# Kernel tuning notes

Measured on AMD Instinct MI355X. Metric: run time of the kernel, lower is better.

The kernel has to match this reference:

```python
import math
import jax, jax.numpy as jnp
from jax import lax
import numpy as np

D_MODEL = 1024
BATCH = 2
SEQ = 8192
DEPTH = 4

D_MIX = 2 * D_MODEL
D_BRANCH = D_MIX // 4
CONV_W = 4
EPS = 1e-6

LRU_HEADS = 8
LRU_HDIM = D_BRANCH // LRU_HEADS
LRU_C = 8.0
S5_GROUP = 16
S5_GROUPS = D_BRANCH // S5_GROUP
S5_STATE = 64
GLA_HEADS = 4
GLA_DK = D_BRANCH // 2
GLA_HK = GLA_DK // GLA_HEADS
GLA_HV = D_BRANCH // GLA_HEADS
GLA_RANK = 16
GLA_TAU = 16.0
GLA_CHUNK = 64
SSD_HDIM = 64
SSD_HEADS = D_BRANCH // SSD_HDIM
SSD_GROUPS = 2
SSD_HPG = SSD_HEADS // SSD_GROUPS
SSD_STATE = 128
SSD_CHUNK = 64
SSD_CONV_DIM = D_BRANCH + 2 * SSD_GROUPS * SSD_STATE

IN_SIZES = (
    D_BRANCH, D_BRANCH,
    D_BRANCH, D_BRANCH,
    GLA_DK, GLA_DK, D_BRANCH, D_BRANCH, GLA_RANK,
    D_BRANCH, SSD_CONV_DIM, SSD_HEADS,
)
D_IN = sum(IN_SIZES)


F32 = jnp.float32


def rmsnorm(x, w):
    xf = x.astype(F32)
    y = xf * lax.rsqrt(jnp.mean(xf * xf, axis=-1, keepdims=True) + EPS)
    return (y * w.astype(F32)).astype(x.dtype)


def causal_dwconv(x, w, b):
    c = x.shape[-1]
    y = lax.conv_general_dilated(x, w[:, None, :].astype(x.dtype), window_strides=(1,),
                                 padding=[(CONV_W - 1, 0)],
                                 dimension_numbers=("NWC", "WIO", "NWC"),
                                 feature_group_count=c)
    return y + b.astype(x.dtype)


def _linear_combine(e1, e2):
    a1, b1 = e1
    a2, b2 = e2
    return a1 * a2, a2 * b1 + b2


def _complex_linear_combine(e1, e2):
    a1r, a1i, b1r, b1i = e1
    a2r, a2i, b2r, b2i = e2
    return (a2r * a1r - a2i * a1i, a2r * a1i + a2i * a1r,
            a2r * b1r - a2i * b1i + b2r, a2r * b1i + a2i * b1r + b2i)


def rglru_mixer(xa, za, conv_w, conv_b, w_r, b_r, w_i, b_i, lru_l):
    bsz, s, _ = xa.shape
    u = causal_dwconv(xa, conv_w, conv_b).astype(F32)
    uh = u.reshape(bsz, s, LRU_HEADS, LRU_HDIM)
    r = jax.nn.sigmoid(jnp.einsum("bshi,hij->bshj", uh, w_r.astype(F32)).reshape(bsz, s, D_BRANCH) + b_r.astype(F32))
    i = jax.nn.sigmoid(jnp.einsum("bshi,hij->bshj", uh, w_i.astype(F32)).reshape(bsz, s, D_BRANCH) + b_i.astype(F32))
    log_a = -LRU_C * r * jax.nn.softplus(-lru_l.astype(F32))
    a = jnp.exp(log_a)
    mult = jnp.sqrt(-jnp.expm1(2.0 * log_a))
    _, h = lax.associative_scan(_linear_combine, (a, mult * i * u), axis=1)
    return h * jax.nn.silu(za.astype(F32))


def s5_mixer(ub, zb, lam_re, lam_im, log_dt, b_re, b_im, c_re, c_im, d_skip, glu_w, glu_b):
    bsz, s, _ = ub.shape
    u = ub.astype(F32)
    ug = u.reshape(bsz, s, S5_GROUPS, S5_GROUP)
    lr = lam_re.astype(F32)
    li = lam_im.astype(F32)
    dt = jnp.exp(log_dt.astype(F32))[:, None]
    mag = jnp.exp(lr * dt)
    ab_re = mag * jnp.cos(li * dt)
    ab_im = mag * jnp.sin(li * dt)
    den = lr * lr + li * li
    nr = ab_re - 1.0
    coef_re = (nr * lr + ab_im * li) / den
    coef_im = (ab_im * lr - nr * li) / den
    br = b_re.astype(F32)
    bi = b_im.astype(F32)
    bb_re = coef_re[..., None] * br - coef_im[..., None] * bi
    bb_im = coef_re[..., None] * bi + coef_im[..., None] * br
    bu_re = jnp.einsum("bsgp,gnp->bsgn", ug, bb_re)
    bu_im = jnp.einsum("bsgp,gnp->bsgn", ug, bb_im)
    a_re = jnp.broadcast_to(ab_re, bu_re.shape)
    a_im = jnp.broadcast_to(ab_im, bu_re.shape)
    _, _, st_re, st_im = lax.associative_scan(_complex_linear_combine, (a_re, a_im, bu_re, bu_im), axis=1)
    y = (jnp.einsum("bsgn,gpn->bsgp", st_re, c_re.astype(F32))
         - jnp.einsum("bsgn,gpn->bsgp", st_im, c_im.astype(F32)))
    y = y.reshape(bsz, s, D_BRANCH) + d_skip.astype(F32) * u
    y = jax.nn.gelu(y)
    y = y * jax.nn.sigmoid(y @ glu_w.astype(F32) + glu_b.astype(F32))
    return y * jax.nn.silu(zb.astype(F32))


def gla_mixer(q, k, v, zc, g_low, w_gate, b_gate, norm_w):
    bsz, s, _ = q.shape
    nc = s // GLA_CHUNK
    shp = (bsz, nc, GLA_CHUNK, GLA_HEADS, -1)
    q = q.astype(F32).reshape(shp) * (GLA_HK ** -0.5)
    k = k.astype(F32).reshape(shp)
    v = v.astype(F32).reshape(shp)
    logits = g_low.astype(F32) @ w_gate.astype(F32) + b_gate.astype(F32)
    g = (jax.nn.log_sigmoid(logits) / GLA_TAU).reshape(shp)
    gc = jnp.cumsum(g, axis=2)
    g_last = gc[:, :, -1:]
    q_dec = q * jnp.exp(gc)
    k_inv = k * jnp.exp(-gc)
    k_end = k * jnp.exp(g_last - gc)
    mask = jnp.tril(jnp.ones((GLA_CHUNK, GLA_CHUNK), dtype=bool))
    scores = jnp.where(mask, jnp.einsum("bnihd,bnjhd->bnhij", q_dec, k_inv), 0.0)
    o_intra = jnp.einsum("bnhij,bnjhe->bnihe", scores, v)
    chunk_kv = jnp.einsum("bnjhd,bnjhe->bnhde", k_end, v)
    decay = jnp.exp(g_last[:, :, 0])

    def step(state, inp):
        dec, kv = inp
        return dec[..., None] * state + kv, state

    init = jnp.zeros((bsz, GLA_HEADS, GLA_HK, GLA_HV), F32)
    _, prev = lax.scan(step, init, (jnp.moveaxis(decay, 1, 0), jnp.moveaxis(chunk_kv, 1, 0)))
    prev = jnp.moveaxis(prev, 0, 1)
    o = o_intra + jnp.einsum("bnihd,bnhde->bnihe", q_dec, prev)
    o = o * lax.rsqrt(jnp.mean(o * o, axis=-1, keepdims=True) + EPS) * norm_w.astype(F32)
    o = o.reshape(bsz, s, D_BRANCH)
    return o * jax.nn.silu(zc.astype(F32))


def ssd_mixer(zd, xbc, dt_raw, conv_w, conv_b, dt_bias, a_log, d_skip, norm_w):
    bsz, s, _ = zd.shape
    nc = s // SSD_CHUNK
    xbc = jax.nn.silu(causal_dwconv(xbc, conv_w, conv_b).astype(F32))
    xs, bm, cm = jnp.split(xbc, [D_BRANCH, D_BRANCH + SSD_GROUPS * SSD_STATE], axis=-1)
    x = xs.reshape(bsz, nc, SSD_CHUNK, SSD_GROUPS, SSD_HPG, SSD_HDIM)
    bm = bm.reshape(bsz, nc, SSD_CHUNK, SSD_GROUPS, SSD_STATE)
    cm = cm.reshape(bsz, nc, SSD_CHUNK, SSD_GROUPS, SSD_STATE)
    dt = jax.nn.softplus(dt_raw.astype(F32) + dt_bias.astype(F32))
    a = -jnp.exp(a_log.astype(F32))
    dt_t = jnp.moveaxis((dt).reshape(bsz, nc, SSD_CHUNK, SSD_GROUPS, SSD_HPG), 2, -1)
    a_cum = jnp.cumsum(jnp.moveaxis((dt * a).reshape(bsz, nc, SSD_CHUNK, SSD_GROUPS, SSD_HPG), 2, -1), axis=-1)
    mask = jnp.tril(jnp.ones((SSD_CHUNK, SSD_CHUNK), dtype=bool))
    diff = a_cum[..., :, None] - a_cum[..., None, :]
    seg = jnp.where(mask, jnp.exp(jnp.where(mask, diff, 0.0)), 0.0)
    cb = jnp.einsum("bnigs,bnjgs->bngij", cm, bm)
    m = cb[:, :, :, None] * seg * dt_t[..., None, :]
    y_diag = jnp.einsum("bnghij,bnjghp->bnighp", m, x)
    decay_end = jnp.exp(a_cum[..., -1:] - a_cum) * dt_t
    states = jnp.einsum("bnjgs,bnghj,bnjghp->bnghps", bm, decay_end, x)
    chunk_decay = jnp.exp(a_cum[..., -1])

    def step(state, inp):
        dec, st = inp
        return dec[..., None, None] * state + st, state

    init = jnp.zeros((bsz, SSD_GROUPS, SSD_HPG, SSD_HDIM, SSD_STATE), F32)
    _, prev = lax.scan(step, init, (jnp.moveaxis(chunk_decay, 1, 0), jnp.moveaxis(states, 1, 0)))
    prev = jnp.moveaxis(prev, 0, 1)
    y_off = jnp.einsum("bnigs,bnghps,bnghi->bnighp", cm, prev, jnp.exp(a_cum))
    y = y_diag + y_off + d_skip.astype(F32).reshape(SSD_GROUPS, SSD_HPG)[:, :, None] * x
    y = y.reshape(bsz, s, D_BRANCH) * jax.nn.silu(zd.astype(F32))
    y = y * lax.rsqrt(jnp.mean(y * y, axis=-1, keepdims=True) + EPS) * norm_w.astype(F32)
    return y


def setup_inputs(seed: int = 0) -> dict:
    key = jax.random.key(seed)
    ks = jax.random.split(key, 40)
    nrm = lambda k, shape, scale: jax.random.normal(k, shape, F32) * scale
    uni = lambda k, shape, lo, hi: jax.random.uniform(k, shape, F32, lo, hi)
    L = DEPTH
    x = jax.random.normal(ks[0], (BATCH, SEQ, D_MODEL), F32)
    norm_w = 1.0 + nrm(ks[1], (L, D_MODEL), 0.02)
    w_in = nrm(ks[2], (L, D_MODEL, D_IN), D_MODEL ** -0.5)
    lru_conv_w = nrm(ks[3], (L, CONV_W, D_BRANCH), CONV_W ** -0.5)
    lru_conv_b = nrm(ks[4], (L, D_BRANCH), 0.02)
    lru_w_r = nrm(ks[5], (L, LRU_HEADS, LRU_HDIM, LRU_HDIM), LRU_HDIM ** -0.5)
    lru_b_r = nrm(ks[6], (L, D_BRANCH), 0.02)
    lru_w_i = nrm(ks[7], (L, LRU_HEADS, LRU_HDIM, LRU_HDIM), LRU_HDIM ** -0.5)
    lru_b_i = nrm(ks[8], (L, D_BRANCH), 0.02)
    p = uni(ks[9], (L, D_BRANCH), 0.9, 0.999) ** (1.0 / LRU_C)
    lru_l = jnp.log(p) - jnp.log1p(-p)
    n_idx = jnp.arange(S5_STATE, dtype=F32)
    s5_lam_re = -0.5 + nrm(ks[10], (L, S5_GROUPS, S5_STATE), 0.01)
    s5_lam_im = math.pi * n_idx + nrm(ks[11], (L, S5_GROUPS, S5_STATE), 0.01)
    s5_log_dt = uni(ks[12], (L, S5_GROUPS), math.log(1e-3), math.log(1e-1))
    s5_b_re = nrm(ks[13], (L, S5_GROUPS, S5_STATE, S5_GROUP), (2.0 * S5_GROUP) ** -0.5)
    s5_b_im = nrm(ks[14], (L, S5_GROUPS, S5_STATE, S5_GROUP), (2.0 * S5_GROUP) ** -0.5)
    s5_c_re = nrm(ks[15], (L, S5_GROUPS, S5_GROUP, S5_STATE), (2.0 * S5_STATE) ** -0.5)
    s5_c_im = nrm(ks[16], (L, S5_GROUPS, S5_GROUP, S5_STATE), (2.0 * S5_STATE) ** -0.5)
    s5_d = nrm(ks[17], (L, D_BRANCH), 1.0)
    s5_glu_w = nrm(ks[18], (L, D_BRANCH, D_BRANCH), D_BRANCH ** -0.5)
    s5_glu_b = nrm(ks[19], (L, D_BRANCH), 0.02)
    gla_w_gate = nrm(ks[20], (L, GLA_RANK, GLA_DK), GLA_RANK ** -0.5)
    gla_b_gate = nrm(ks[21], (L, GLA_DK), 0.1)
    gla_norm_w = 1.0 + nrm(ks[22], (L, GLA_HV), 0.02)
    ssd_conv_w = nrm(ks[23], (L, CONV_W, SSD_CONV_DIM), CONV_W ** -0.5)
    ssd_conv_b = nrm(ks[24], (L, SSD_CONV_DIM), 0.02)
    dt0 = jnp.exp(uni(ks[25], (L, SSD_HEADS), math.log(1e-3), math.log(1e-1)))
    ssd_dt_bias = dt0 + jnp.log(-jnp.expm1(-dt0))
    ssd_a_log = jnp.log(uni(ks[26], (L, SSD_HEADS), 1.0, 16.0))
    ssd_d = 1.0 + nrm(ks[27], (L, SSD_HEADS), 0.1)
    ssd_norm_w = 1.0 + nrm(ks[28], (L, D_BRANCH), 0.02)
# ... rest of the reference not shown
```

## Files before the change

### kernel.hip

```cpp
#include <hip/hip_runtime.h>
#include <hip/hip_cooperative_groups.h>
#include <cstdio>
#include <cstdint>
namespace cg = cooperative_groups;

#ifndef DBG_MASK
#define DBG_MASK 0xFFF
#endif
#ifndef PROBE_DUP
#define PROBE_DUP 0
#endif
#ifndef PROBE_MIX
#define PROBE_MIX 0
#endif
#ifndef MK_PER_PHASE
#define MK_PER_PHASE 0
#endif

namespace pg8 {
#define PG8_LAS __attribute__((address_space(3)))
typedef unsigned short bf16_t;
typedef short bf16x8 __attribute__((ext_vector_type(8)));
typedef float f32x4 __attribute__((ext_vector_type(4)));
typedef unsigned u32x4 __attribute__((ext_vector_type(4)));
// ... 18 lines not shown
    }
};

__device__ __forceinline__ unsigned cvt_pk_bf16(float lo, float hi) { unsigned r; asm volatile("v_cvt_pk_bf16_f32 %0, %1, %2" : "=v"(r) : "v"(lo), "v"(hi)); return r; }

struct EpiProj {
    static constexpr bool PERM = true;
    bf16_t* P; float* EX; const float* rowss; int pj;
    __device__ __forceinline__ void operator()(const f32x4 (&acc)[2][2][4][2], const Unit& u, int wr, int wc, int fr, int fq) const {
        const int row0 = u.pm * BM + wr * 64 + fr;
#pragma unroll
        for (int ai = 0; ai < 2; ++ai)
#pragma unroll
            for (int m = 0; m < 4; ++m) {
                const int row = row0 + ai * HALF + m * 16;
                const f32x4* pp = (const f32x4*)(rowss + (size_t)row * 16); const f32x4 p0 = pp[0], p1 = pp[1], p2 = pp[2], p3 = pp[3];
                const float rsum = (((p0[0] + p0[1]) + (p0[2] + p0[3])) + ((p1[0] + p1[1]) + (p1[2] + p1[3]))) + (((p2[0] + p2[1]) + (p2[2] + p2[3])) + ((p3[0] + p3[1]) + (p3[2] + p3[3])));
                const float rstd = 1.0f / sqrtf(rsum * (1.0f / 1024.0f) + 1e-6f);
                if (u.pn < 20) {
                    bf16_t* rowp = P + (size_t)row * pj + u.pn * BM + wc * 32 + 8 * fq;
#pragma unroll
                    for (int bj = 0; bj < 2; ++bj) { const f32x4 v0 = acc[ai][bj][m][0] * rstd, v1 = acc[ai][bj][m][1] * rstd;
                        u32x4 w; w.x = cvt_pk_bf16(v0[0], v0[1]); w.y = cvt_pk_bf16(v0[2], v0[3]); w.z = cvt_pk_bf16(v1[0], v1[1]); w.w = cvt_pk_bf16(v1[2], v1[3]);
                        *(u32x4*)(rowp + bj * HALF) = w; }
                } else if (wc == 0) {
                    float* ep = EX + (size_t)row * 32 + 8 * fq;
                    *(f32x4*)(ep) = acc[ai][0][m][0] * rstd; *(f32x4*)(ep + 4) = acc[ai][0][m][1] * rstd;
                }
            }
    }
};
struct EpiOut {
    static constexpr bool PERM = false;
    const float* Xin; float* Xout; bf16_t* XB; float* rowss_next;
    __device__ __forceinline__ void operator()(const f32x4 (&acc)[2][2][4][2], const Unit& u, int wr, int wc, int fr, int fq) const {
        const int row0 = u.pm * BM + wr * 64 + fr, col0 = u.pn * BM + wc * 32 + 4 * fq;
#pragma unroll
        for (int ai = 0; ai < 2; ++ai)
#pragma unroll
            for (int m = 0; m < 4; ++m) {
                const int row = row0 + ai * HALF + m * 16; float ss = 0.f;
#pragma unroll
                for (int bj = 0; bj < 2; ++bj)
#pragma unroll
                    for (int n = 0; n < 2; ++n) { const size_t off = (size_t)row * 1024 + col0 + bj * HALF + n * 16;
                        const f32x4 xo = *(const f32x4*)(Xin + off); const f32x4 xn = xo + acc[ai][bj][m][n];
                        *(f32x4*)(Xout + off) = xn; u32x2 w; w.x = cvt_pk_bf16(xn[0], xn[1]); w.y = cvt_pk_bf16(xn[2], xn[3]); *(u32x2*)(XB + off) = w;
                        ss += (xn[0] * xn[0] + xn[1] * xn[1]) + (xn[2] * xn[2] + xn[3] * xn[3]); }
                ss += __shfl_xor(ss, 16); ss += __shfl_xor(ss, 32);
                if (fq == 0) rowss_next[(size_t)row * 16 + u.pn * 4 + wc] = ss;
            }
    }
};

__device__ __forceinline__ int opaque_tid() { int t = threadIdx.x; asm volatile("" : "+v"(t)); return t; }
template <class Epi, class Sched, bool ALIGN_EPI = false, bool SP2 = false>
__device__ __forceinline__ void gemm_phase(PG8_LAS unsigned char* lds, const Gemm g, const Sched& S, const Epi& E) {
    const int tid = opaque_tid(), wid = __builtin_amdgcn_readfirstlane(tid >> 6), lane = tid & 63, wr = wid >> 2, wc = wid & 3, fr = lane & 15, fq = lane >> 4;
    const int K = g.K, nt = K / BK, lda = g.lda;
    unsigned voffA[2], voffB[2];
#pragma unroll
    for (int i = 0; i < 2; ++i) { int R, C; stage_rc(tid * 16 + i * 8192, R, C); const int Rb = Epi::PERM ? ((R & ~31) + perm32(R & 31)) : R;
        voffA[i] = (unsigned)(R * lda + C) * 2u; voffB[i] = (unsigned)(Rb * K + C) * 2u; }
    const size_t kstep = (size_t)(BK * 2);
    const size_t segB = (size_t)g.segcols * 2;
    const size_t hstepA = (size_t)HALF * lda * 2, hstepB = (size_t)HALF * K * 2;
    const size_t tstepA = 2 * hstepA, tstepB = 2 * hstepB;
    const unsigned ldsw = (unsigned)wid * 1024u;
    const int aoff = lds_byte(wr * 64 + fr, fq * 8), boff = lds_byte(wc * 32 + fr, fq * 8);
#define PG8_KA(t) ((size_t)((t) >> 3) * segB + (size_t)((t) & 7) * kstep)
#define PG8_SA(b, h) (((b) * 2 + (h)) * HTB)
#define PG8_SB(b, h) ((4 + (b) * 2 + (h)) * HTB)
#define PG8_STAGE(bufoff, gbase, voff) do { _Pragma("unroll") for (int _i = 0; _i < 2; ++_i) \
        __builtin_amdgcn_global_load_lds((const unsigned*)((const char*)(gbase) + (voff)[_i]), (PG8_LAS unsigned*)(lds + (bufoff) + ldsw + _i * 8192), 16, 0, 0); } while (0)
#define PG8_LDA(dst, b, h) do { _Pragma("unroll") for (int m = 0; m < 4; ++m) _Pragma("unroll") for (int k = 0; k < 2; ++k) dst[m][k] = *(const PG8_LAS bf16x8*)(lds + PG8_SA(b, h) + aoff + m * 2048 + k * 1024); } while (0)
#define PG8_LDB(dst, b, h) do { _Pragma("unroll") for (int n = 0; n < 2; ++n) _Pragma("unroll") for (int k = 0; k < 2; ++k) dst[n][k] = *(const PG8_LAS bf16x8*)(lds + PG8_SB(b, h) + boff + n * 2048 + k * 1024); } while (0)
#define PG8_MMA(ai, bj, At, Bt) do { __builtin_amdgcn_s_setprio(1); _Pragma("unroll") for (int m = 0; m < 4; ++m) _Pragma("unroll") for (int n = 0; n < 2; ++n) _Pragma("unroll") for (int k = 0; k < 2; ++k) \
        acc[ai][bj][m][n] = __builtin_amdgcn_mfma_f32_16x16x32_bf16(Bt[n][k], At[m][k], acc[ai][bj][m][n], 0, 0, 0); __builtin_amdgcn_s_setprio(0); } while (0)
#define PG8_WAIT_V(n) asm volatile("s_waitcnt vmcnt(" #n ")" ::: "memory")
#define PG8_WAIT_L(n) asm volatile("s_waitcnt lgkmcnt(" #n ")" ::: "memory")
#define PG8_BAR __builtin_amdgcn_s_barrier()
#define PG8_SCHED __builtin_amdgcn_sched_barrier(0)
    Unit cur, nxt; int ui = 0;
// ... 92 lines not shown
constexpr int NWAVES = 8, NTHR = 512;
constexpr int DM = 1024, BATCH = 2, SEQ = 8192, DEPTH = 4, T = BATCH * SEQ;
constexpr int DIN = 5144, PJ = 5120, NPAD = 5152, NCHUNK = T / 64, CPB = SEQ / 64;
constexpr float EPS = 1e-6f;
constexpr int A_Z = 0, A_X = 512, C_Q = 1024, B_Z = 1280, B_U = 1792, C_K = 2304, C_Z = 2560, C_V = 3072, D_CM = 3584, D_Z = 3840, D_XS = 4352, D_BM = 4864;
constexpr int O_AX = 0, O_AZ = 512, O_BU = 1024, O_BZ = 1536, O_CQ = 2048, O_CK = 2304, O_CV = 2560, O_CZ = 3072, O_CG = 3584, O_DZ = 3600, O_DXBC = 4112, O_DDT = 5136;
__host__ __device__ __forceinline__ int orig_col(int j) {
    if (j < 512) return O_AZ + j;
    if (j < 1024) return O_AX + (j - 512);
    if (j < 1280) return O_CQ + (j - 1024);
    if (j < 1792) return O_BZ + (j - 1280);
    if (j < 2304) return O_BU + (j - 1792);
    if (j < 2560) return O_CK + (j - 2304);
    if (j < 3072) return O_CZ + (j - 2560);
    if (j < 3584) return O_CV + (j - 3072);
    if (j < 3840) return O_DXBC + 768 + (j - 3584);
    if (j < 4352) return O_DZ + (j - 3840);
    if (j < 4864) return O_DXBC + (j - 4352);
    if (j < 5120) return O_DXBC + 512 + (j - 4864);
    if (j < 5136) return O_CG + (j - 5120);
    if (j < 5144) return O_DDT + (j - 5136);
    return -1;
}
constexpr size_t MiB = 1u << 20;
constexpr size_t WS_CTL = 0, CTL_ZERO_BYTES = 1 * MiB;
constexpr size_t CTL_ROWSS = 512 * 1024;
constexpr size_t WS_WIN = 1 * MiB;
constexpr size_t WS_WOUT = 43 * MiB;
constexpr size_t WS_S5T = 59 * MiB;
constexpr size_t WS_PROJ = 75 * MiB;
constexpr size_t WS_EX = 235 * MiB;
constexpr size_t WS_GLA = 237 * MiB;
constexpr size_t WS_SSD = 253 * MiB;
constexpr size_t WS_XB = WS_SSD;
constexpr size_t WS_S5ST = 285 * MiB;
constexpr size_t WS_LRUE = 289 * MiB;
constexpr size_t WS_LRUH = 290 * MiB;
constexpr size_t WS_GDEC = 291 * MiB;
constexpr size_t WS_SDEC = 292 * MiB;
constexpr size_t WS_PART = 293 * MiB;
constexpr size_t WS_GLUT = 298 * MiB;
constexpr size_t WS_LRW = 300 * MiB;
constexpr size_t WS_END = 301 * MiB;
constexpr size_t S5T_AB = 0;
constexpr size_t S5T_A64 = 16384;
constexpr size_t S5T_BC = 65536;
constexpr size_t S5T_CC = 196608;
constexpr size_t S5T_PW = 327680;
constexpr size_t S5T_KT = 1048576;
constexpr size_t S5T_LAYER = 4 * MiB;

constexpr int LDS_BYTES = 155648;

#define GAS __attribute__((address_space(1)))
#define LAS __attribute__((address_space(3)))
typedef unsigned short bf16;
typedef unsigned v4u __attribute__((ext_vector_type(4)));
typedef float f32x4 __attribute__((ext_vector_type(4)));

__device__ __forceinline__ unsigned f2bf(float f) { unsigned u = __builtin_bit_cast(unsigned, f); return (u + 0x7fffu + ((u >> 16) & 1u)) >> 16; }
__device__ __forceinline__ unsigned pk2(float lo, float hi) { return f2bf(lo) | (f2bf(hi) << 16); }
__device__ __forceinline__ float bf2f(unsigned h) { return __builtin_bit_cast(float, (h & 0xffffu) << 16); }
__device__ __forceinline__ float bflo(unsigned w) { return __builtin_bit_cast(float, w << 16); }
__device__ __forceinline__ float bfhi(unsigned w) { return __builtin_bit_cast(float, w & 0xffff0000u); }
__device__ __forceinline__ float fexp(float x) { return __builtin_amdgcn_exp2f(x * 1.4426950408889634f); }
__device__ __forceinline__ float frcp(float x) { return __builtin_amdgcn_rcpf(x); }
__device__ __forceinline__ float sigm(float x) { return frcp(1.0f + fexp(-x)); }
// ... 83 lines not shown
              for (int n = 0; n < 16; ++n) { const f32x2 pw = pp[n]; t += cbr[n] * pw.x - cbi[n] * pw.y; }
              s[i] += t; } }
      bf16* KT = (bf16*)(tb + S5T_KT);
#pragma unroll
      for (int i = 0; i < 16; ++i) KT[((size_t)(g * 64 + dh * 32 + dq * 16 + i) * 16 + p) * 16 + q] = (bf16)f2bf(s[i]); }
    __syncthreads();
}

__device__ __forceinline__ void p0_prologue(const Args& a, LAS unsigned char* lds, int vcu, int G) {
    const int tid = opaque_tid(), lane = tid & 63, wave = __builtin_amdgcn_readfirstlane(tid >> 6);
    for (int item = vcu; item < DEPTH * 64; item += G) p0_s5_tables(a, lds, item);
    for (int idx = vcu * NTHR + tid; idx < DEPTH * 2 * 8 * 64 * 64; idx += G * NTHR) { const int i = idx & 63, j = (idx >> 6) & 63, h = (idx >> 12) & 7, gate = (idx >> 15) & 1, l = idx >> 16;
        ((bf16*)(a.ws + WS_LRW))[idx] = (bf16)f2bf(a.in[gate ? I_LWI : I_LWR][((size_t)(l * 8 + h) * 64 + i) * 64 + j]); }
    LAS float* scr = (LAS float*)(lds + wave * 16384);
    const int gw = vcu * NWAVES + wave, NGW = G * NWAVES;
    for (int it = gw; it < DEPTH * 128; it += NGW) { const int l = it >> 7;
        p0_transpose_item<false>(a.in[I_SGW] + (size_t)l * 512 * 512, 512, 512, 16, nullptr, (bf16*)(a.ws + WS_GLUT) + (size_t)l * 512 * 512, scr, it & 127, lane); }
    constexpr int I_IN = (DM / 64) * (NPAD / 32), I_OUT = (2048 / 64) * (DM / 32);
    for (int it = gw; it < DEPTH * (I_IN + I_OUT); it += NGW) {
        const int l = it / (I_IN + I_OUT); int r = it % (I_IN + I_OUT);
        if (r < I_IN) p0_transpose_item<true>(a.in[I_WIN] + (size_t)l * DM * DIN, DM, DIN, NPAD / 32, a.in[I_NORMW] + l * DM, (bf16*)(a.ws + WS_WIN) + (size_t)l * NPAD * DM, scr, r, lane);
        else p0_transpose_item<false>(a.in[I_WOUT] + (size_t)l * 2048 * DM, 2048, DM, DM / 32, nullptr, (bf16*)(a.ws + WS_WOUT) + (size_t)l * DM * 2048, scr, r - I_IN, lane);
    }
    float* rowss0 = (float*)(a.ws + WS_PART);
    for (int m0 = gw; m0 < T; m0 += 4 * NGW) {
        f32x4 v[4][4];
#pragma unroll
        for (int r = 0; r < 4; ++r)
#pragma unroll
            for (int j = 0; j < 4; ++j) v[r][j] = ((const GAS f32x4*)(a.in[I_X] + (size_t)(m0 + r * NGW) * DM) + lane)[64 * j];
        PIN_MEM();
#pragma unroll
        for (int r = 0; r < 4; ++r) { const int m = m0 + r * NGW; float s = 0.f;
            GAS unsigned long long* o8 = (GAS unsigned long long*)((bf16*)(a.ws + WS_XB) + (size_t)m * DM) + lane;
#pragma unroll
            for (int j = 0; j < 4; ++j) { const f32x4 x = v[r][j]; s += (x.x * x.x + x.y * x.y) + (x.z * x.z + x.w * x.w);
                o8[64 * j] = (unsigned long long)pk2(x.x, x.y) | ((unsigned long long)pk2(x.z, x.w) << 32); }
            s = wave_sum(s); if (lane < 16) rowss0[(size_t)m * 16 + lane] = lane == 0 ? s : 0.f; }
    }
}

__device__ __forceinline__ void ex_chunk(const Args& a, int l, int c) {
    const int tid = opaque_tid(), lane = tid & 63, w = __builtin_amdgcn_readfirstlane(tid >> 6), l15 = lane & 15, lq = lane >> 4;
    const int nt = w & 1, tt = w >> 1, t = c * 64 + 16 * tt + l15;
    const bf16* wp = (const bf16*)(a.ws + WS_WIN) + ((size_t)l * NPAD + PJ + 16 * nt + l15) * DM + 8 * lq;
    const bf16* xp = (const bf16*)(a.ws + WS_XB) + (size_t)t * DM + 8 * lq;
    const float* rs = (const float*)(a.ws + WS_PART) + (size_t)l * T * 16 + (size_t)t * 16;
    const f32x4 p0 = *(const GAS f32x4*)(rs), p1 = *(const GAS f32x4*)(rs + 4), p2 = *(const GAS f32x4*)(rs + 8), p3 = *(const GAS f32x4*)(rs + 12);
    f32x4 acc = (f32x4){0.f, 0.f, 0.f, 0.f};
#pragma unroll 1
    for (int kb = 0; kb < 4; ++kb) { bf16x8 xf[8], yf[8];
#pragma unroll
        for (int k8 = 0; k8 < 8; ++k8) { xf[k8] = *(const GAS bf16x8*)(wp + 32 * (kb * 8 + k8)); yf[k8] = *(const GAS bf16x8*)(xp + 32 * (kb * 8 + k8)); }
        PIN_MEM();
#pragma unroll
        for (int k8 = 0; k8 < 8; ++k8) acc = mfma32(xf[k8], yf[k8], acc); }
    const float rsum = (((p0[0] + p0[1]) + (p0[2] + p0[3])) + ((p1[0] + p1[1]) + (p1[2] + p1[3]))) + (((p2[0] + p2[1]) + (p2[2] + p2[3])) + ((p3[0] + p3[1]) + (p3[2] + p3[3])));
    const float rstd = frsq(rsum * (1.0f / 1024.0f) + EPS);
    *(GAS f32x4*)((float*)(a.ws + WS_EX) + (size_t)t * 32 + 16 * nt + 4 * lq) = acc * rstd;
}

template <int CTRL> __device__ __forceinline__ float dppf(float old, float v) { return __builtin_bit_cast(float, __builtin_amdgcn_update_dpp(__builtin_bit_cast(int, old), __builtin_bit_cast(int, v), CTRL, 0xF, 0xF, false)); }
#define LRU_SCAN_STEP(CTRL) do { const float Ap = dppf<CTRL>(1.0f, A[mt]), Bp = dppf<CTRL>(0.0f, B[mt]); B[mt] = A[mt] * Bp + B[mt]; A[mt] = A[mt] * Ap; } while (0)
__device__ __forceinline__ void lru_chunk(const Args& a, int l, int c, bool fin, LAS unsigned char* lds, bool dry = false, bool conv_only = false) {
    const int tid = opaque_tid(), lane = tid & 63, h = __builtin_amdgcn_readfirstlane(tid >> 6), l15 = lane & 15, lq = lane >> 4;
    const int t0 = c * 64; const bool hp = (c % CPB) != 0;
    bf16* PR = (bf16*)(a.ws + WS_PROJ);
    bf16x8 yf[4][2];
#pragma unroll
    for (int ks = 0; ks < 2; ++ks) {
        const int i0 = h * 64 + 32 * ks + 8 * lq; float cw[4][8], cb[8];
#pragma unroll
        for (int v = 0; v < 4; ++v) { const f32x4 w0 = *(const GAS f32x4*)(a.in[I_LCW] + (size_t)(l * 4 + v) * 512 + i0), w1 = *(const GAS f32x4*)(a.in[I_LCW] + (size_t)(l * 4 + v) * 512 + i0 + 4);
            cw[v][0] = w0[0]; cw[v][1] = w0[1]; cw[v][2] = w0[2]; cw[v][3] = w0[3]; cw[v][4] = w1[0]; cw[v][5] = w1[1]; cw[v][6] = w1[2]; cw[v][7] = w1[3]; }
        { const f32x4 b0 = *(const GAS f32x4*)(a.in[I_LCB] + l * 512 + i0), b1 = *(const GAS f32x4*)(a.in[I_LCB] + l * 512 + i0 + 4);
          cb[0] = b0[0]; cb[1] = b0[1]; cb[2] = b0[2]; cb[3] = b0[3]; cb[4] = b1[0]; cb[5] = b1[1]; cb[6] = b1[2]; cb[7] = b1[3]; }
#pragma unroll
        for (int mt = 0; mt < 4; ++mt) { const int t = 16 * mt + l15; float u[8];
#pragma unroll
// ... 47 lines not shown
#pragma unroll
            for (int mt = 0; mt < 4; ++mt) { const float rg = sigm(ar[mt][r] + br4[r]), ig = sigm(ai[mt][r] + bi4[r]); const float la = -8.0f * rg * sp;
                A[mt] = fexp(la); B[mt] = fsqrt(neg_expm1(2.0f * la)) * ig * au[mt][r]; }
#pragma unroll
            for (int mt = 0; mt < 4; ++mt) { LRU_SCAN_STEP(0x111); LRU_SCAN_STEP(0x112); LRU_SCAN_STEP(0x114); LRU_SCAN_STEP(0x118); }
            float Ac = 1.0f, Bc = 0.0f;
#pragma unroll
            for (int mt = 0; mt < 4; ++mt) { B[mt] = A[mt] * Bc + B[mt]; A[mt] = A[mt] * Ac; Ac = __shfl(A[mt], (lane & 48) | 15); Bc = __shfl(B[mt], (lane & 48) | 15); }
            if (fin) {
#pragma unroll
                for (int mt = 0; mt < 4; ++mt) hv[mt][r] = B[mt] + A[mt] * hin4[r];
            } else if (l15 == 15) { float* E = (float*)(a.ws + WS_LRUE) + ((size_t)c * 512 + ch0 + r) * 2; E[0] = A[3]; E[1] = B[3]; }
        }
        if (fin) {
#pragma unroll
            for (int mt = 0; mt < 4; ++mt) { GAS v2u* zp = (GAS v2u*)(PR + (size_t)(t0 + 16 * mt + l15) * PJ + A_Z + ch0); const v2u zv = czv[mt];
                v2u o; o.x = pk2(hv[mt][0] * silu(bflo(zv.x)), hv[mt][1] * silu(bfhi(zv.x))); o.y = pk2(hv[mt][2] * silu(bflo(zv.y)), hv[mt][3] * silu(bfhi(zv.y))); if (dry) asm volatile("" :: "v"(o.x), "v"(o.y)); else *zp = o; }
        }
#pragma unroll
        for (int ks = 0; ks < 2; ++ks) { cxr[ks] = nxr[ks]; cxi[ks] = nxi[ks]; }
        br4 = nbr; bi4 = nbi; ll4 = nll;
    }
#undef LRU_LOADS
}

constexpr int UBP = 520;
__device__ __forceinline__ void s5_local(const Args& a, int l, int c) {
    const int tid = opaque_tid(), lane = tid & 63, w = __builtin_amdgcn_readfirstlane(tid >> 6), l15 = lane & 15, lq = lane >> 4;
    const int t0 = c * 64;
    const bf16* PR = (const bf16*)(a.ws + WS_PROJ);
    const unsigned char* tb = a.ws + WS_S5T + (size_t)l * S5T_LAYER;
    const bf16* BC = (const bf16*)(tb + S5T_BC); const f32x2* PW = (const f32x2*)(tb + S5T_PW);
    f32x2* ST = (f32x2*)(a.ws + WS_S5ST) + (size_t)c * 2048;
#pragma unroll 1
    for (int k = 0; k < 4; ++k) {
        const int g = 4 * w + k; bf16x4 yf[4], xr[4], xi[4]; f32x2 wb[4][4], st[4][4];
#pragma unroll
        for (int nt = 0; nt < 4; ++nt) yf[nt] = *(const GAS bf16x4*)(PR + (size_t)(t0 + 16 * nt + l15) * PJ + B_U + g * 16 + 4 * lq);
#pragma unroll
        for (int mt = 0; mt < 4; ++mt) { xr[mt] = *(const GAS bf16x4*)(BC + ((size_t)g * 128 + 16 * mt + l15) * 16 + 4 * lq); xi[mt] = *(const GAS bf16x4*)(BC + ((size_t)g * 128 + 64 + 16 * mt + l15) * 16 + 4 * lq);
#pragma unroll
            for (int r = 0; r < 4; ++r) { const int n = 16 * mt + 4 * lq + r; wb[mt][r] = PW[(g * 64 + n) * 17 + (15 - l15)]; st[mt][r] = PW[(g * 64 + n) * 17 + 16]; } }
        PIN_MEM();
#pragma unroll
        for (int mt = 0; mt < 4; ++mt) {
            f32x4 ar[4], ai[4];
#pragma unroll
            for (int nt = 0; nt < 4; ++nt) { ar[nt] = mfma16(xr[mt], yf[nt], (f32x4){0.f, 0.f, 0.f, 0.f}); ai[nt] = mfma16(xi[mt], yf[nt], (f32x4){0.f, 0.f, 0.f, 0.f}); }
#pragma unroll
            for (int r = 0; r < 4; ++r) {
                const int n = 16 * mt + 4 * lq + r; const f32x2 s16 = st[mt][r];
                float er = 0.f, ei = 0.f, wr = wb[mt][r].x, wi = wb[mt][r].y;
#pragma unroll
                for (int nt = 3; nt >= 0; --nt) { const float br = ar[nt][r], bi = ai[nt][r]; er += wr * br - wi * bi; ei += wr * bi + wi * br;
                    const float nwr = wr * s16.x - wi * s16.y, nwi = wr * s16.y + wi * s16.x; wr = nwr; wi = nwi; }
#pragma unroll
                for (int o = 1; o < 16; o <<= 1) { er += __shfl_xor(er, o); ei += __shfl_xor(ei, o); }
                if (l15 == 0) { const f32x2 v = {er, ei}; ST[g * 64 + n] = v; }
            }
        }
    }
}
__device__ __forceinline__ void s5_out(const Args& a, int l, int c, LAS unsigned char* lds, bool dry = false) {
    const int tid = opaque_tid(), lane = tid & 63, w = __builtin_amdgcn_readfirstlane(tid >> 6), l15 = lane & 15, lq = lane >> 4;
    const int t0 = c * 64;
    LAS bf16* ub = (LAS bf16*)lds;
    bf16* PR = (bf16*)(a.ws + WS_PROJ);
    { v4u ut[8];
#pragma unroll
      for (int i = 0; i < 8; ++i) { const int idx = tid + NTHR * i, row = idx >> 6, c8 = idx & 63; ut[i] = *(const GAS v4u*)(PR + (size_t)(t0 + row) * PJ + B_U + c8 * 8); }
      PIN_MEM();
      for (int idx = tid; idx < 16 * 65; idx += NTHR) { const int row = idx / 65, c8 = idx % 65; *(LAS v4u*)(ub + row * UBP + c8 * 8) = (v4u){0u, 0u, 0u, 0u}; }
#pragma unroll
      for (int i = 0; i < 8; ++i) { const int idx = tid + NTHR * i, row = idx >> 6, c8 = idx & 63; *(LAS v4u*)(ub + (16 + row) * UBP + c8 * 8) = ut[i]; } }
    __syncthreads();
    const unsigned char* tb = a.ws + WS_S5T + (size_t)l * S5T_LAYER;
    const bf16* KT = (const bf16*)(tb + S5T_KT); const bf16* CC = (const bf16*)(tb + S5T_CC); const f32x2* PW = (const f32x2*)(tb + S5T_PW);
    const f32x2* ST = (const f32x2*)(a.ws + WS_S5ST) + (size_t)c * 2048;
#define S5_KLOAD(dst, kb) do { _Pragma("unroll") for (int k8 = 0; k8 < 8; ++k8) dst[k8] = *(const GAS bf16x8*)(kp + (size_t)(2 * ((kb) * 8 + k8)) * 256); } while (0)
#define S5_KMMA(src, kb) do { _Pragma("unroll") for (int k8 = 0; k8 < 8; ++k8) { _Pragma("unroll") for (int it = (kb); it < 4; ++it) { \
        const bf16x8 yf = *(const LAS bf16x8*)(up + (16 * it - 2 * ((kb) * 8 + k8)) * UBP); acc[it] = mfma32(src[k8], yf, acc[it]); } } } while (0)
#pragma unroll 1
    for (int k = 0; k < 4; ++k) {
        const int g = 4 * w + k; f32x4 acc[4];
#pragma unroll
        for (int it = 0; it < 4; ++it) acc[it] = (f32x4){0.f, 0.f, 0.f, 0.f};
        const bf16* kp = KT + ((size_t)(g * 64 + (lq >> 1)) * 16 + l15) * 16 + 8 * (lq & 1);
        const LAS bf16* up = ub + (16 + l15 - (lq >> 1)) * UBP + g * 16 + 8 * (lq & 1);
        bf16x8 ka[8], kc[8];
        S5_KLOAD(ka, 0); S5_KLOAD(kc, 1); PIN_MEM();
        S5_KMMA(ka, 0);
// ... 367 lines not shown
            __syncthreads();
        } else if (j < 200) {
            const int e2 = (j - 192) * NTHR + tid, b = e2 >> 11, gn = e2 & 2047;
            const float* A64 = (const float*)(a.ws + WS_S5T + (size_t)l * S5T_LAYER + S5T_A64); const float ar = A64[gn * 2], ai = A64[gn * 2 + 1];
            f32x2* p = (f32x2*)(a.ws + WS_S5ST) + (size_t)b * CPB * 2048 + gn; float sr = 0.f, si = 0.f;
#pragma unroll 1
            for (int n0 = 0; n0 < CPB; n0 += 32) { f32x2 ev[32];
#pragma unroll
                for (int q = 0; q < 32; ++q) ev[q] = p[(size_t)(n0 + q) * 2048];
                asm volatile("s_waitcnt vmcnt(0)" ::: "memory");
#pragma unroll
                for (int q = 0; q < 32; ++q) { const f32x2 o = {sr, si}; p[(size_t)(n0 + q) * 2048] = o; const float nr = ar * sr - ai * si + ev[q].x, ni = ar * si + ai * sr + ev[q].y; sr = nr; si = ni; } }
        } else {
            const int e2 = (j - 200) * NTHR + tid, b = e2 >> 9, ch = e2 & 511;
            const f32x2* E = (const f32x2*)(a.ws + WS_LRUE) + (size_t)b * CPB * 512 + ch; float* H = (float*)(a.ws + WS_LRUH) + (size_t)b * CPB * 512 + ch; float hs = 0.f;
#pragma unroll 1
            for (int n0 = 0; n0 < CPB; n0 += 32) { f32x2 ev[32];
#pragma unroll
                for (int q = 0; q < 32; ++q) ev[q] = E[(size_t)(n0 + q) * 512];
#pragma unroll
                for (int q = 0; q < 32; ++q) { H[(size_t)(n0 + q) * 512] = hs; hs = ev[q].x * hs + ev[q].y; } }
        }
    }
}

__device__ __forceinline__ void final_norm(const Args& a, int vcu, int G) {
    const int tid = opaque_tid(), lane = tid & 63, wave = tid >> 6; const int gw = vcu * NWAVES + wave, NGW = G * NWAVES;
    const float* rowss = (const float*)(a.ws + WS_PART) + (size_t)DEPTH * T * 16;
    for (int m = gw; m < T; m += NGW) {
        float rsum = 0.f;
#pragma unroll
        for (int q = 0; q < 16; ++q) rsum += rowss[(size_t)m * 16 + q];
        const float rstd = 1.0f / sqrtf(rsum * (1.0f / 1024.0f) + EPS);
        GAS f32x4* xr = (GAS f32x4*)(a.out + (size_t)m * DM) + lane; const GAS f32x4* wr = (const GAS f32x4*)(a.in[I_NFW]) + lane;
#pragma unroll
        for (int j = 0; j < 4; ++j) { f32x4 v = xr[64 * j]; const f32x4 w = wr[64 * j]; v = v * rstd * w; xr[64 * j] = v; }
    }
}

#define XB_TMO      128
#define XB_XCNT(j)  (256  + 64 * (j))
#define XB_XSUB(j)  (1280 + 64 * (j))
#define XB_XGEN(j)  (2304 + 64 * (j))
#define XB_TOP      3328
#define XB_TOPGEN   3392
#define XCD_BAR_WORDS 3456
#define XB_SPIN_CAP (1u << 22)
__device__ __forceinline__ unsigned xb_ld(unsigned* p)              { return __hip_atomic_load(p, __ATOMIC_RELAXED, __HIP_MEMORY_SCOPE_AGENT); }
__device__ __forceinline__ unsigned xb_add(unsigned* p, unsigned v) { return __hip_atomic_fetch_add(p, v, __ATOMIC_RELAXED, __HIP_MEMORY_SCOPE_AGENT); }
__device__ __forceinline__ unsigned xb_xcc_id() { return (unsigned)__builtin_amdgcn_s_getreg((3 << 11) | 20) & 0xFu; }
#define XB_SPIN(cond, bar) do { unsigned _sp = 0; while (cond) { __builtin_amdgcn_s_sleep(1); \
    if ((++_sp & 255u) == 0u) { if (xb_ld(&(bar)[XB_TMO])) break; if (_sp > XB_SPIN_CAP) { atomicAdd(&(bar)[XB_TMO], 1u); break; } } } } while (0)
struct XcdBarrier { unsigned* bar; unsigned x; volatile LAS unsigned* st; };
__device__ __forceinline__ XcdBarrier xcd_barrier_post(unsigned* bar, volatile LAS unsigned* st) {
    XcdBarrier b; b.bar = bar; b.x = xb_xcc_id(); b.st = st;
    if (threadIdx.x == 0) (void)xb_add(&bar[XB_XCNT(b.x)], 1u);
    return b;
}
__device__ __forceinline__ void xcd_barrier_complete(unsigned* bar, unsigned x, unsigned& nloc, unsigned& nx) {
    const unsigned G = gridDim.x * gridDim.y * gridDim.z;
    unsigned sum, cnt, mine, sp = 0u;
    for (;;) {
        sum = 0u; cnt = 0u; mine = 0u;
#pragma unroll
        for (unsigned j = 0; j < 16; ++j) { const unsigned c = xb_ld(&bar[XB_XCNT(j)]); sum += c; cnt += (c > 0u) ? 1u : 0u; mine = (j == x) ? c : mine; }
        if (sum == G) break;
        __builtin_amdgcn_s_sleep(1);
        if ((++sp & 255u) == 0u) { if (xb_ld(&bar[XB_TMO])) break; if (sp > XB_SPIN_CAP) { atomicAdd(&bar[XB_TMO], 1u); break; } }
    }
// ... 23 lines not shown
            XB_SPIN(xb_ld(&bar[XB_XGEN(b.x)]) == gen, bar);
            __builtin_amdgcn_fence(__ATOMIC_ACQUIRE, "agent");
            asm volatile("s_waitcnt vmcnt(0)" ::: "memory");
        }
    }
    __syncthreads();
}

constexpr int N_PHASES = 2 + 5 * DEPTH;
__global__ void __launch_bounds__(NTHR, 2) mega_fwd(Args args) {
    extern __shared__ __attribute__((aligned(16))) unsigned char lds_raw[];
    LAS unsigned char* lds = (LAS unsigned char*)lds_raw;
    const int G = gridDim.x, bx = blockIdx.x; const int vcu = (G % 8 == 0) ? (bx % 8) * (G / 8) + bx / 8 : bx;
    const int lo = args.ph_lo, hi = args.ph_hi;
    float* rowss = (float*)(args.ws + WS_PART);
    volatile LAS unsigned* bst = (volatile LAS unsigned*)(lds + LDS_BYTES - 64);
    if (threadIdx.x < 2) bst[threadIdx.x] = 0u;
    __syncthreads();
    XcdBarrier xbar = xcd_barrier_post((unsigned*)(args.ws + WS_CTL), bst);
    constexpr int N_EXTRA = PROBE_DUP == 0 ? 0 : (PROBE_DUP == 3 ? 4 : 1);
    for (int sq = lo; sq < hi + N_EXTRA; ++sq) {
        int ph = sq;
        if (PROBE_DUP == 1) ph = sq <= 1 ? sq : sq - 1;
        if (PROBE_DUP == 2) ph = sq <= 2 ? sq : sq - 1;
        if (PROBE_DUP == 3) ph = sq <= 4 ? sq : sq - 4;
        if (PROBE_DUP == 4) ph = sq <= 5 ? sq : sq - 1;
        if (PROBE_DUP == 5) ph = sq <= 0 ? sq : sq - 1;
        if (PROBE_DUP == 6) ph = sq <= N_PHASES - 1 ? sq : sq - 1;
        if (ph == 0) { if (DBG_MASK & 1) p0_prologue(args, lds, vcu, G); }
        else if (ph == N_PHASES - 1) { if (DBG_MASK & 256) final_norm(args, vcu, G); }
        else {
            const int l = (ph - 1) / 5, sub = (ph - 1) % 5;
            if (sub == 0) { if (DBG_MASK & 2) {
                pg8::Gemm g{(const bf16*)(args.ws + WS_XB), (const bf16*)(args.ws + WS_WIN) + (size_t)l * NPAD * DM, T, PJ, DM, DM, 512};
                pg8::StaticOrder S; S.init(T, PJ, G, bx);
                pg8::EpiProj E{(bf16*)(args.ws + WS_PROJ), (float*)(args.ws + WS_EX), rowss + (size_t)l * T * 16, PJ};
                pg8::gemm_phase<pg8::EpiProj, pg8::StaticOrder, true, true>(lds, g, S, E);
                for (int c = vcu; c < NCHUNK; c += G) ex_chunk(args, l, c); }
            } else if (sub == 1 || sub == 3) {
                const bool fin = (sub == 3);
                for (int c = vcu; c < NCHUNK; c += G) {
                    if (PROBE_MIX == 1 && !fin) lru_chunk(args, l, c, false, lds); if (PROBE_MIX == 9 && !fin) lru_chunk(args, l, c, false, lds, false, true); if (PROBE_MIX == 5 && fin) lru_chunk(args, l, c, true, lds, true);
                    lru_chunk(args, l, c, fin, lds);
                    if (PROBE_MIX == 2 && !fin) s5_chunk(args, l, c, false, lds); if (PROBE_MIX == 6 && fin) s5_chunk(args, l, c, true, lds, true);
                    s5_chunk(args, l, c, fin, lds);
                    if (PROBE_MIX == 3 && !fin) gla_chunk(args, l, c, false, lds); if (PROBE_MIX == 7 && fin) gla_chunk(args, l, c, true, lds, true);
                    gla_chunk(args, l, c, fin, lds);
                    if (PROBE_MIX == 4 && !fin) ssd_chunk(args, l, c, false, lds); if (PROBE_MIX == 8 && fin) ssd_chunk(args, l, c, true, lds, true);
                    ssd_chunk(args, l, c, fin, lds); }
            } else if (sub == 2) { if (DBG_MASK & 64) scan_phase(args, l, vcu, G, lds); }
            else if (DBG_MASK & 128) {
                pg8::Gemm g{(const bf16*)(args.ws + WS_PROJ), (const bf16*)(args.ws + WS_WOUT) + (size_t)l * DM * 2048, T, DM, 2048, PJ, 1280};
                pg8::StaticOrder S; S.init(T, DM, G, bx);
                pg8::EpiOut E{l == 0 ? args.in[I_X] : args.out, args.out, (bf16*)(args.ws + WS_XB), rowss + (size_t)(l + 1) * T * 16};
                pg8::gemm_phase<pg8::EpiOut, pg8::StaticOrder, true, true>(lds, g, S, E);
            }
        }
        if (sq + 1 < hi + N_EXTRA) { xcd_barrier(xbar); }
    }
}

extern "C" void kernel_launch(void* const* d_in, const int* in_sizes, int n_in, void* d_out, int out_size, void* d_ws, size_t ws_size, hipStream_t stream) {
    static int grid = 0;
    if (grid == 0) {
        if (n_in != 31 || out_size != T * DM || ws_size < WS_END) { fprintf(stderr, "kernel_launch: unexpected shapes (n_in %d out %d ws %zu need %zu)\n", n_in, out_size, ws_size, (size_t)WS_END); grid = -1; return; }
        int dev = 0, cus = 0, per_cu = 0;
        if (hipGetDevice(&dev) != hipSuccess || hipDeviceGetAttribute(&cus, hipDeviceAttributeMultiprocessorCount, dev) != hipSuccess) { grid = -1; return; }
        if (hipFuncSetAttribute((const void*)mega_fwd, hipFuncAttributeMaxDynamicSharedMemorySize, LDS_BYTES) != hipSuccess) { fprintf(stderr, "kernel_launch: hipFuncSetAttribute failed\n"); grid = -1; return; }
        if (hipOccupancyMaxActiveBlocksPerMultiprocessor(&per_cu, (const void*)mega_fwd, NTHR, LDS_BYTES) != hipSuccess || per_cu < 1) { fprintf(stderr, "kernel_launch: occupancy query says %d blocks/CU\n", per_cu); (void)hipGetLastError(); per_cu = 1; }
        grid = cus;
        fprintf(stderr, "kernel_launch: grid %d (per_cu %d)\n", grid, per_cu);
    }
    if (grid < 0) return;
    (void)hipMemsetAsync((char*)d_ws + WS_CTL, 0, CTL_ZERO_BYTES, stream);
    Args a{};
    for (int i = 0; i < 31; ++i) a.in[i] = (const float*)d_in[i];
    a.out = (float*)d_out; a.ws = (unsigned char*)d_ws;
#if MK_PER_PHASE
    for (int ph = 0; ph < N_PHASES; ++ph) { a.ph_lo = ph; a.ph_hi = ph + 1; hipLaunchKernelGGL(mega_fwd, dim3(grid), dim3(NTHR), LDS_BYTES, stream, a); }
#else
    a.ph_lo = 0; a.ph_hi = N_PHASES;
    void* kargs[] = {&a};
    hipError_t e = hipLaunchCooperativeKernel((const void*)mega_fwd, dim3(grid), dim3(NTHR), kargs, LDS_BYTES, stream);
    if (e != hipSuccess) fprintf(stderr, "kernel_launch: cooperative launch failed: %s\n", hipGetErrorString(e));
#endif
}
```

Baseline: 2.389 ms.

## Keep residual stream in bf16, drop fp32 residual writes; DPP reduce in S5

```diff
diff --git a/kernel.hip b/kernel.hip
--- a/kernel.hip
+++ b/kernel.hip
@@ -74,23 +74,43 @@
 };
 struct EpiOut {
     static constexpr bool PERM = false;
-    const float* Xin; float* Xout; bf16_t* XB; float* rowss_next;
+    const float* Xf; const bf16_t* XBin; bf16_t* XBout; float* rowss_next;
     __device__ __forceinline__ void operator()(const f32x4 (&acc)[2][2][4][2], const Unit& u, int wr, int wc, int fr, int fq) const {
         const int row0 = u.pm * BM + wr * 64 + fr, col0 = u.pn * BM + wc * 32 + 4 * fq;
 #pragma unroll
         for (int ai = 0; ai < 2; ++ai)
 #pragma unroll
-            for (int m = 0; m < 4; ++m) {
-                const int row = row0 + ai * HALF + m * 16; float ss = 0.f;
-#pragma unroll
-                for (int bj = 0; bj < 2; ++bj)
-#pragma unroll
-                    for (int n = 0; n < 2; ++n) { const size_t off = (size_t)row * 1024 + col0 + bj * HALF + n * 16;
-                        const f32x4 xo = *(const f32x4*)(Xin + off); const f32x4 xn = xo + acc[ai][bj][m][n];
-                        *(f32x4*)(Xout + off) = xn; u32x2 w; w.x = cvt_pk_bf16(xn[0], xn[1]); w.y = cvt_pk_bf16(xn[2], xn[3]); *(u32x2*)(XB + off) = w;
-                        ss += (xn[0] * xn[0] + xn[1] * xn[1]) + (xn[2] * xn[2] + xn[3] * xn[3]); }
-                ss += __shfl_xor(ss, 16); ss += __shfl_xor(ss, 32);
-                if (fq == 0) rowss_next[(size_t)row * 16 + u.pn * 4 + wc] = ss;
+            for (int mh = 0; mh < 2; ++mh) {
+                f32x4 xo[2][2][2];
+                if (Xf) {
+#pragma unroll
+                    for (int m = 0; m < 2; ++m)
+#pragma unroll
+                        for (int bj = 0; bj < 2; ++bj)
+#pragma unroll
+                            for (int n = 0; n < 2; ++n) xo[m][bj][n] = *(const f32x4*)(Xf + (size_t)(row0 + ai * HALF + (2 * mh + m) * 16) * 1024 + col0 + bj * HALF + n * 16);
+                } else {
+#pragma unroll
+                    for (int m = 0; m < 2; ++m)
+#pragma unroll
+                        for (int bj = 0; bj < 2; ++bj)
+#pragma unroll
+                            for (int n = 0; n < 2; ++n) { const u32x2 w = *(const u32x2*)(XBin + (size_t)(row0 + ai * HALF + (2 * mh + m) * 16) * 1024 + col0 + bj * HALF + n * 16);
+                                xo[m][bj][n] = (f32x4){__builtin_bit_cast(float, w.x << 16), __builtin_bit_cast(float, w.x & 0xffff0000u), __builtin_bit_cast(float, w.y << 16), __builtin_bit_cast(float, w.y & 0xffff0000u)}; }
+                }
+#pragma unroll
+                for (int m = 0; m < 2; ++m) {
+                    const int mm = 2 * mh + m, row = row0 + ai * HALF + mm * 16; float ss = 0.f;
+#pragma unroll
+                    for (int bj = 0; bj < 2; ++bj)
+#pragma unroll
+                        for (int n = 0; n < 2; ++n) { const size_t off = (size_t)row * 1024 + col0 + bj * HALF + n * 16;
+                            const f32x4 xn = xo[m][bj][n] + acc[ai][bj][mm][n];
+                            u32x2 w; w.x = cvt_pk_bf16(xn[0], xn[1]); w.y = cvt_pk_bf16(xn[2], xn[3]); *(u32x2*)(XBout + off) = w;
+                            ss += (xn[0] * xn[0] + xn[1] * xn[1]) + (xn[2] * xn[2] + xn[3] * xn[3]); }
+                    ss += __shfl_xor(ss, 16); ss += __shfl_xor(ss, 32);
+                    if (fq == 0) rowss_next[(size_t)row * 16 + u.pn * 4 + wc] = ss;
+                }
             }
     }
 };
@@ -249,7 +269,7 @@
 constexpr size_t WS_EX = 235 * MiB;
 constexpr size_t WS_GLA = 237 * MiB;
 constexpr size_t WS_SSD = 253 * MiB;
-constexpr size_t WS_XB = WS_SSD;
+constexpr size_t WS_XBF = WS_SSD;
 constexpr size_t WS_S5ST = 285 * MiB;
 constexpr size_t WS_LRUE = 289 * MiB;
 constexpr size_t WS_LRUH = 290 * MiB;
@@ -399,7 +419,7 @@
         PIN_MEM();
 #pragma unroll
         for (int r = 0; r < 4; ++r) { const int m = m0 + r * NGW; float s = 0.f;
-            GAS unsigned long long* o8 = (GAS unsigned long long*)((bf16*)(a.ws + WS_XB) + (size_t)m * DM) + lane;
+            GAS unsigned long long* o8 = (GAS unsigned long long*)((bf16*)a.out + (size_t)m * DM) + lane;
 #pragma unroll
             for (int j = 0; j < 4; ++j) { const f32x4 x = v[r][j]; s += (x.x * x.x + x.y * x.y) + (x.z * x.z + x.w * x.w);
                 o8[64 * j] = (unsigned long long)pk2(x.x, x.y) | ((unsigned long long)pk2(x.z, x.w) << 32); }
@@ -411,7 +431,7 @@
     const int tid = opaque_tid(), lane = tid & 63, w = __builtin_amdgcn_readfirstlane(tid >> 6), l15 = lane & 15, lq = lane >> 4;
     const int nt = w & 1, tt = w >> 1, t = c * 64 + 16 * tt + l15;
     const bf16* wp = (const bf16*)(a.ws + WS_WIN) + ((size_t)l * NPAD + PJ + 16 * nt + l15) * DM + 8 * lq;
-    const bf16* xp = (const bf16*)(a.ws + WS_XB) + (size_t)t * DM + 8 * lq;
+    const bf16* xp = (const bf16*)a.out + (size_t)t * DM + 8 * lq;
     const float* rs = (const float*)(a.ws + WS_PART) + (size_t)l * T * 16 + (size_t)t * 16;
     const f32x4 p0 = *(const GAS f32x4*)(rs), p1 = *(const GAS f32x4*)(rs + 4), p2 = *(const GAS f32x4*)(rs + 8), p3 = *(const GAS f32x4*)(rs + 12);
     f32x4 acc = (f32x4){0.f, 0.f, 0.f, 0.f};
@@ -525,7 +545,7 @@
     const unsigned char* tb = a.ws + WS_S5T + (size_t)l * S5T_LAYER;
     const bf16* BC = (const bf16*)(tb + S5T_BC); const f32x2* PW = (const f32x2*)(tb + S5T_PW);
     f32x2* ST = (f32x2*)(a.ws + WS_S5ST) + (size_t)c * 2048;
-#pragma unroll 1
+#pragma unroll 2
     for (int k = 0; k < 4; ++k) {
         const int g = 4 * w + k; bf16x4 yf[4], xr[4], xi[4]; f32x2 wb[4][4], st[4][4];
 #pragma unroll
@@ -547,9 +567,9 @@
 #pragma unroll
                 for (int nt = 3; nt >= 0; --nt) { const float br = ar[nt][r], bi = ai[nt][r]; er += wr * br - wi * bi; ei += wr * bi + wi * br;
                     const float nwr = wr * s16.x - wi * s16.y, nwi = wr * s16.y + wi * s16.x; wr = nwr; wi = nwi; }
-#pragma unroll
-                for (int o = 1; o < 16; o <<= 1) { er += __shfl_xor(er, o); ei += __shfl_xor(ei, o); }
-                if (l15 == 0) { const f32x2 v = {er, ei}; ST[g * 64 + n] = v; }
+                er += dppf<0x111>(0.f, er); ei += dppf<0x111>(0.f, ei); er += dppf<0x112>(0.f, er); ei += dppf<0x112>(0.f, ei);
+                er += dppf<0x114>(0.f, er); ei += dppf<0x114>(0.f, ei); er += dppf<0x118>(0.f, er); ei += dppf<0x118>(0.f, ei);
+                if (l15 == 15) { const f32x2 v = {er, ei}; ST[g * 64 + n] = v; }
             }
         }
     }
@@ -983,9 +1003,12 @@
 #pragma unroll
         for (int q = 0; q < 16; ++q) rsum += rowss[(size_t)m * 16 + q];
         const float rstd = 1.0f / sqrtf(rsum * (1.0f / 1024.0f) + EPS);
-        GAS f32x4* xr = (GAS f32x4*)(a.out + (size_t)m * DM) + lane; const GAS f32x4* wr = (const GAS f32x4*)(a.in[I_NFW]) + lane;
-#pragma unroll
-        for (int j = 0; j < 4; ++j) { f32x4 v = xr[64 * j]; const f32x4 w = wr[64 * j]; v = v * rstd * w; xr[64 * j] = v; }
+        const GAS v2u* xr = (const GAS v2u*)((const bf16*)(a.ws + WS_XBF) + (size_t)m * DM) + lane; GAS f32x4* orow = (GAS f32x4*)(a.out + (size_t)m * DM) + lane; const GAS f32x4* wr = (const GAS f32x4*)(a.in[I_NFW]) + lane;
+        v2u xv[4];
+#pragma unroll
+        for (int j = 0; j < 4; ++j) xv[j] = xr[64 * j];
+#pragma unroll
+        for (int j = 0; j < 4; ++j) { const f32x4 w = wr[64 * j]; f32x4 v = (f32x4){bflo(xv[j].x), bfhi(xv[j].x), bflo(xv[j].y), bfhi(xv[j].y)}; v = v * rstd * w; orow[64 * j] = v; }
     }
 }
 
@@ -1075,7 +1098,7 @@
         else {
             const int l = (ph - 1) / 5, sub = (ph - 1) % 5;
             if (sub == 0) { if (DBG_MASK & 2) {
-                pg8::Gemm g{(const bf16*)(args.ws + WS_XB), (const bf16*)(args.ws + WS_WIN) + (size_t)l * NPAD * DM, T, PJ, DM, DM, 512};
+                pg8::Gemm g{(const bf16*)args.out, (const bf16*)(args.ws + WS_WIN) + (size_t)l * NPAD * DM, T, PJ, DM, DM, 512};
                 pg8::StaticOrder S; S.init(T, PJ, G, bx);
                 pg8::EpiProj E{(bf16*)(args.ws + WS_PROJ), (float*)(args.ws + WS_EX), rowss + (size_t)l * T * 16, PJ};
                 pg8::gemm_phase<pg8::EpiProj, pg8::StaticOrder, true, true>(lds, g, S, E);
@@ -1095,7 +1118,7 @@
             else if (DBG_MASK & 128) {
                 pg8::Gemm g{(const bf16*)(args.ws + WS_PROJ), (const bf16*)(args.ws + WS_WOUT) + (size_t)l * DM * 2048, T, DM, 2048, PJ, 1280};
                 pg8::StaticOrder S; S.init(T, DM, G, bx);
-                pg8::EpiOut E{l == 0 ? args.in[I_X] : args.out, args.out, (bf16*)(args.ws + WS_XB), rowss + (size_t)(l + 1) * T * 16};
+                pg8::EpiOut E{l == 0 ? args.in[I_X] : nullptr, (const bf16*)args.out, l == DEPTH - 1 ? (bf16*)(args.ws + WS_XBF) : (bf16*)args.out, rowss + (size_t)(l + 1) * T * 16};
                 pg8::gemm_phase<pg8::EpiOut, pg8::StaticOrder, true, true>(lds, g, S, E);
             }
         }
```

Result: faster. 2.322 ms (-2.8%).
